# Kernel tuning notes

Measured on AMD Instinct MI355X. Metric: run time of the kernel, lower is better.

The kernel has to match this reference:

```python
import jax, jax.numpy as jnp
from jax import lax

D_MODEL = 1024
BATCH = 2
SEQ = 8192
DEPTH = 2

GRID_W = 64
CTX_LEN = 256
HEAD_DIM = 64
A_Q_HEADS = 6
A_KV_HEADS = 2
WINDOW = 128
BLOCK = 128
B_Q_HEADS = 6
B_KV_HEADS = 2
C_HEADS = 6
NA_KH_MAX = 8
NA_KW = 16
NA_QW = 16
NA_SLAB = NA_QW + NA_KW
N_BRANCH = 3
A_WIDTH = A_Q_HEADS * HEAD_DIM
B_WIDTH = B_Q_HEADS * HEAD_DIM
C_WIDTH = C_HEADS * HEAD_DIM
MLP_HIDDEN = 4 * D_MODEL
ROPE_THETA = 10000.0
NORM_EPS = 1e-6
NEG_INF = -1e30
SPLIT_SIZES = (A_Q_HEADS * HEAD_DIM, A_KV_HEADS * HEAD_DIM, A_KV_HEADS * HEAD_DIM,
               B_Q_HEADS * HEAD_DIM, B_KV_HEADS * HEAD_DIM, B_KV_HEADS * HEAD_DIM,
               C_HEADS * HEAD_DIM, C_HEADS * HEAD_DIM, C_HEADS * HEAD_DIM,
               N_BRANCH * D_MODEL)
IN_COLS = (A_Q_HEADS + 2 * A_KV_HEADS + B_Q_HEADS + 2 * B_KV_HEADS + 3 * C_HEADS) * HEAD_DIM + N_BRANCH * D_MODEL


def rms_norm(x, gain):
    x32 = x.astype(jnp.float32)
    y = x32 * lax.rsqrt(jnp.mean(x32 * x32, axis=-1, keepdims=True) + NORM_EPS)
    return (y * gain.astype(jnp.float32)).astype(x.dtype)


def modulate(h, shift, scale):
    return h * (1 + scale) + shift


def axial_angles(n_tok):
    pos = jnp.arange(n_tok)
    row = (pos // GRID_W).astype(jnp.float32)
    col = (pos % GRID_W).astype(jnp.float32)
    n_freq = HEAD_DIM // 4
    freqs = ROPE_THETA ** (-jnp.arange(n_freq, dtype=jnp.float32) / n_freq)
    ang = jnp.concatenate([row[:, None] * freqs, col[:, None] * freqs], axis=-1)
    return jnp.cos(ang), jnp.sin(ang)


def rope_2d(x, cos, sin):
    xp = x.reshape(x.shape[:-1] + (HEAD_DIM // 2, 2))
    x0, x1 = xp[..., 0], xp[..., 1]
    c = cos[:, None, :].astype(x.dtype)
    s = sin[:, None, :].astype(x.dtype)
    return jnp.stack([x0 * c - x1 * s, x0 * s + x1 * c], axis=-1).reshape(x.shape)


def to_heads(t, n_heads):
    return t.reshape(t.shape[:2] + (n_heads, HEAD_DIM))


def split_cols(p):
    out = []
    start = 0
    for n in SPLIT_SIZES:
        out.append(p[..., start:start + n])
        start += n
    return out


def dense_context_attn(q, k, v, sink):
    bsz, lq, hkv, g, _ = q.shape
    s = jnp.einsum('bqkgd,bmkd->bkgqm', q, k).astype(jnp.float32) * (HEAD_DIM ** -0.5)
    if sink is not None:
        sink_col = jnp.broadcast_to(sink.astype(jnp.float32).reshape(hkv, g)[None, :, :, None, None], s.shape[:-1] + (1,))
        s = jnp.concatenate([s, sink_col], axis=-1)
    p = jax.nn.softmax(s, axis=-1)
    if sink is not None:
        p = p[..., :-1]
    o = jnp.einsum('bkgqm,bmkd->bqkgd', p.astype(v.dtype), v)
    return o.reshape(bsz, lq, hkv * g * HEAD_DIM)


def window_attention_latent(q, k, v, k_ctx, v_ctx, sink):
    bsz, seq = q.shape[:2]
    nb = seq // BLOCK
    g = A_Q_HEADS // A_KV_HEADS
    scale = HEAD_DIM ** -0.5
    qb = q.reshape(bsz, nb, BLOCK, A_KV_HEADS, g, HEAD_DIM)

    def band(t):
        tp = jnp.pad(t, ((0, 0), (BLOCK, BLOCK), (0, 0), (0, 0))).reshape(bsz, nb + 2, BLOCK, A_KV_HEADS, HEAD_DIM)
        return jnp.concatenate([tp[:, :-2], tp[:, 1:-1], tp[:, 2:]], axis=2)

    kb, vb = band(k), band(v)
    blk = jnp.arange(nb) * BLOCK
    qpos = blk[:, None, None] + jnp.arange(BLOCK)[None, :, None]
    kpos = (blk - BLOCK)[:, None, None] + jnp.arange(3 * BLOCK)[None, None, :]
    valid = (jnp.abs(qpos - kpos) <= WINDOW) & (kpos >= 0) & (kpos < seq)
    s_win = jnp.einsum('bnqkgd,bnmkd->bnkgqm', qb, kb).astype(jnp.float32) * scale
    s_win = jnp.where(valid[None, :, None, None], s_win, NEG_INF)
    s_ctx = jnp.einsum('bnqkgd,blkd->bnkgql', qb, k_ctx).astype(jnp.float32) * scale
    sink_col = jnp.broadcast_to(sink.astype(jnp.float32).reshape(A_KV_HEADS, g)[None, None, :, :, None, None], s_win.shape[:-1] + (1,))
    p = jax.nn.softmax(jnp.concatenate([s_win, s_ctx, sink_col], axis=-1), axis=-1)
    n_win = 3 * BLOCK
    n_ctx = k_ctx.shape[1]
    p_win = p[..., :n_win].astype(v.dtype)
    p_ctx = p[..., n_win:n_win + n_ctx].astype(v.dtype)
    o = jnp.einsum('bnkgqm,bnmkd->bnqkgd', p_win, vb) + jnp.einsum('bnkgql,blkd->bnqkgd', p_ctx, v_ctx)
    return o.reshape(bsz, seq, A_WIDTH)


def global_attention_latent(q, k, v, k_ctx, v_ctx):
    bsz, seq = q.shape[:2]
    nb = seq // BLOCK
    g = B_Q_HEADS // B_KV_HEADS
    scale = HEAD_DIM ** -0.5
    k_all = jnp.concatenate([k_ctx, k], axis=1)
    v_all = jnp.concatenate([v_ctx, v], axis=1)
    q_blocks = q.reshape(bsz, nb, BLOCK, B_KV_HEADS, g, HEAD_DIM).swapaxes(0, 1)

    def one_block(qb):
        s = jnp.einsum('bqkgd,bmkd->bkgqm', qb, k_all).astype(jnp.float32) * scale
        p = jax.nn.softmax(s, axis=-1).astype(v_all.dtype)
        return jnp.einsum('bkgqm,bmkd->bqkgd', p, v_all)

    o = lax.map(one_block, q_blocks)
    return o.swapaxes(0, 1).reshape(bsz, seq, B_WIDTH)


def neighbourhood_attention_latent(q, k, v, k_ctx, v_ctx, rpb):
    bsz, seq = q.shape[:2]
    rows = seq // GRID_W
    kh = min(NA_KH_MAX, rows)
    ncb = GRID_W // NA_QW
    scale = HEAD_DIM ** -0.5
    q_g = q.reshape(bsz, rows, ncb, NA_QW, C_HEADS, HEAD_DIM)
    k_g = k.reshape(bsz, rows, GRID_W, C_HEADS, HEAD_DIM)
    v_g = v.reshape(bsz, rows, GRID_W, C_HEADS, HEAD_DIM)
    r = jnp.arange(rows)
    row_start = jnp.clip(r - kh // 2, 0, rows - kh)
    row_idx = row_start[:, None] + jnp.arange(kh)[None, :]
    slab_start = jnp.clip(jnp.arange(ncb) * NA_QW - NA_KW // 2, 0, GRID_W - NA_SLAB)
    col_idx = slab_start[:, None] + jnp.arange(NA_SLAB)[None, :]

    def gather(t):
        return jnp.take(jnp.take(t, col_idx, axis=2), row_idx, axis=1)

    k_blk, v_blk = gather(k_g), gather(v_g)
    q_col = jnp.arange(ncb)[:, None] * NA_QW + jnp.arange(NA_QW)[None, :]
    win_start = jnp.clip(q_col - NA_KW // 2, 0, GRID_W - NA_KW)
    key_col = col_idx[:, None, :]
    col_valid = (key_col >= win_start[..., None]) & (key_col < win_start[..., None] + NA_KW)
    col_off = jnp.clip(key_col - q_col[..., None] + NA_KW - 1, 0, 2 * NA_KW - 2)
    row_off = row_idx - r[:, None] + NA_KH_MAX - 1
    bias = jnp.take(jnp.take(rpb, row_off, axis=1), col_off, axis=3)
    bias = bias.transpose(1, 3, 0, 4, 2, 5).astype(jnp.float32)
    s_nb = jnp.einsum('brcqhd,brkcshd->brchqks', q_g, k_blk).astype(jnp.float32) * scale + bias[None]
    s_nb = jnp.where(col_valid[None, None, :, None, :, None, :], s_nb, NEG_INF)
    s_ctx = jnp.einsum('brcqhd,blhd->brchql', q_g, k_ctx).astype(jnp.float32) * scale
    n_nb = kh * NA_SLAB
    p = jax.nn.softmax(jnp.concatenate([s_nb.reshape(s_nb.shape[:5] + (n_nb,)), s_ctx], axis=-1), axis=-1)
    p_nb = p[..., :n_nb].reshape(s_nb.shape).astype(v.dtype)
    p_ctx = p[..., n_nb:].astype(v.dtype)
    o = jnp.einsum('brchqks,brkcshd->brcqhd', p_nb, v_blk) + jnp.einsum('brchql,blhd->brcqhd', p_ctx, v_ctx)
    return o.reshape(bsz, seq, C_WIDTH)


def gated_merge(o_a, o_b, o_c, gates, w_br_a, w_br_b, w_br_c, w_out):
    g_a, g_b, g_c = jnp.split(gates, N_BRANCH, axis=-1)
    merged = (jax.nn.sigmoid(g_a) * (o_a @ w_br_a)
              + jax.nn.sigmoid(g_b) * (o_b @ w_br_b)
              + jax.nn.sigmoid(g_c) * (o_c @ w_br_c))
    return merged @ w_out


def token_mixer(h_lat, h_ctx, cos, sin, w_in, sink_a, qnorm_b, knorm_b, rpb_c,
                w_br_a, w_br_b, w_br_c, w_out, with_ctx_out):
    qa, ka, va, qb, kb, vb, qc, kc, vc, gates = split_cols(h_lat @ w_in)
    qa_c, ka_c, va_c, qb_c, kb_c, vb_c, qc_c, kc_c, vc_c, gates_c = split_cols(h_ctx @ w_in)
    bsz, n_ctx = h_ctx.shape[:2]
    qa = rope_2d(to_heads(qa, A_Q_HEADS), cos, sin)
    ka = rope_2d(to_heads(ka, A_KV_HEADS), cos, sin)
    va = to_heads(va, A_KV_HEADS)
    ka_c, va_c = to_heads(ka_c, A_KV_HEADS), to_heads(va_c, A_KV_HEADS)
    o_a = window_attention_latent(qa, ka, va, ka_c, va_c, sink_a)
    qb = rope_2d(rms_norm(to_heads(qb, B_Q_HEADS), qnorm_b), cos, sin)
    kb = rope_2d(rms_norm(to_heads(kb, B_KV_HEADS), knorm_b), cos, sin)
    vb = to_heads(vb, B_KV_HEADS)
    kb_c = rms_norm(to_heads(kb_c, B_KV_HEADS), knorm_b)
    vb_c = to_heads(vb_c, B_KV_HEADS)
    o_b = global_attention_latent(qb, kb, vb, kb_c, vb_c)
    qc, kc, vc = to_heads(qc, C_HEADS), to_heads(kc, C_HEADS), to_heads(vc, C_HEADS)
    kc_c, vc_c = to_heads(kc_c, C_HEADS), to_heads(vc_c, C_HEADS)
    o_c = neighbourhood_attention_latent(qc, kc, vc, kc_c, vc_c, rpb_c)
    y_lat = gated_merge(o_a, o_b, o_c, gates, w_br_a, w_br_b, w_br_c, w_out)
    if not with_ctx_out:
        return y_lat, None
    qa_c = to_heads(qa_c, A_Q_HEADS).reshape(bsz, n_ctx, A_KV_HEADS, A_Q_HEADS // A_KV_HEADS, HEAD_DIM)
    o_a_c = dense_context_attn(qa_c, ka_c, va_c, sink_a)
    qb_c = rms_norm(to_heads(qb_c, B_Q_HEADS), qnorm_b).reshape(bsz, n_ctx, B_KV_HEADS, B_Q_HEADS // B_KV_HEADS, HEAD_DIM)
    o_b_c = dense_context_attn(qb_c, kb_c, vb_c, None)
    qc_c = to_heads(qc_c, C_HEADS)[:, :, :, None, :]
    o_c_c = dense_context_attn(qc_c, kc_c, vc_c, None)
    y_ctx = gated_merge(o_a_c, o_b_c, o_c_c, gates_c, w_br_a, w_br_b, w_br_c, w_out)
    return y_lat, y_ctx


def sq_relu_mlp(h, w1, w2):
    a = jax.nn.relu(h @ w1)
    return (a * a) @ w2


def setup_inputs(seed: int = 0) -> dict:
    key = jax.random.key(seed)
    ks = jax.random.split(key, 24)

    def nrm(k, shape, scale):
        return jax.random.normal(k, shape, jnp.float32) * scale

    def gain(k, shape):
        return 1.0 + 0.05 * jax.random.normal(k, shape, jnp.float32)

    return {
        "x": nrm(ks[0], (BATCH, SEQ, D_MODEL), 1.0),
        "c": nrm(ks[1], (BATCH, D_MODEL), 1.0),
        "ctx": nrm(ks[2], (BATCH, CTX_LEN, D_MODEL), 1.0),
        "c_ctx": nrm(ks[3], (D_MODEL,), 1.0),
        "w_ada": nrm(ks[4], (DEPTH, D_MODEL, 6 * D_MODEL), 0.5 * D_MODEL ** -0.5),
        "b_ada": nrm(ks[5], (DEPTH, 6 * D_MODEL), 0.02),
# ... rest of the reference not shown
```

## Files before the change

### kernel.hip

```cpp
#include <hip/hip_runtime.h>
#include <hip/hip_cooperative_groups.h>
#include <cstdio>
#include <cstdint>
namespace cg = cooperative_groups;

namespace pg8 {
#define PG8_LAS __attribute__((address_space(3)))
typedef unsigned short bf16_t;
typedef short bf16x8 __attribute__((ext_vector_type(8)));
typedef float f32x4 __attribute__((ext_vector_type(4)));
typedef unsigned u32x4 __attribute__((ext_vector_type(4)));
constexpr int BM = 256, BK = 64, HALF = 128, HTB = HALF * BK * 2, STAGE_BYTES = 8 * HTB, NXCD = 8, WGM = 8;

__host__ __device__ __forceinline__ int lds_byte(int r, int c) { const int st = (r >> 4) * 2 + (c >> 5), rr = r & 15, cc = c & 31, ob = rr * 64 + cc * 2; return st * 1024 + (ob ^ (((ob >> 9) & 1) << 5)); }
__host__ __device__ __forceinline__ void stage_rc(int b, int& R, int& C) { const int st = b / 1024, sb = b % 1024, swz = sb ^ (((sb >> 9) & 1) << 5); R = (st >> 1) * 16 + swz / 64; C = (st & 1) * 32 + (swz % 64) / 2; }
__host__ __device__ __forceinline__ int perm32(int rho) { const int n = rho >> 4, i = rho & 15; return 8 * (i >> 2) + 4 * n + (i & 3); }

struct Unit { int pm, pn; };
struct Gemm { const bf16_t* A; const bf16_t* Bt; int M, N, K, lda, ldb, a_split; size_t a_stride; };

struct StaticOrder {
    int nM, nN, nwg, G, c;
    __host__ __device__ void init(int M, int N, int G_, int c_) { nM = M / BM; nN = N / BM; nwg = nM * nN; G = G_; c = c_; }
    __host__ __device__ bool next(int i, Unit& u) const {
        const long L = (long)i * G + c; if (L >= nwg) return false;
        int wgid = (int)L; { const int q = nwg / NXCD, r = nwg % NXCD, xcd = wgid % NXCD, off = wgid / NXCD; wgid = (xcd < r ? xcd * (q + 1) : r * (q + 1) + (xcd - r) * q) + off; }
        const int nig = WGM * nN, gid = wgid / nig, fm = gid * WGM, gsz = (nM - fm) < WGM ? (nM - fm) : WGM;
        u.pm = fm + ((wgid % nig) % gsz); u.pn = (wgid % nig) / gsz; return true;
    }
};

__device__ __forceinline__ unsigned cvt_pk_bf16(float lo, float hi) { unsigned r; asm volatile("v_cvt_pk_bf16_f32 %0, %1, %2" : "=v"(r) : "v"(lo), "v"(hi)); return r; }


template <class Epi, class Sched, bool ALIGN_EPI = false, bool SP2 = false>
__device__ __forceinline__ void gemm_phase(PG8_LAS unsigned char* lds, const Gemm g, const Sched& S, const Epi& E) {
    int tid_ = threadIdx.x; asm volatile("" : "+v"(tid_));
    const int tid = tid_, wid = __builtin_amdgcn_readfirstlane(tid >> 6), lane = tid & 63, wr = wid >> 2, wc = wid & 3, fr = lane & 15, fq = lane >> 4;
    const int K = g.K, nt = K / BK;
    unsigned voffA[2], voffB[2];
#pragma unroll
    for (int i = 0; i < 2; ++i) { int R, C; stage_rc(tid * 16 + i * 8192, R, C); const int Rb = Epi::PERM ? ((R & ~31) + perm32(R & 31)) : R;
        voffA[i] = (unsigned)(R * g.lda + C) * 2u; voffB[i] = (unsigned)(Rb * g.ldb + C) * 2u; }
    const size_t kstep = (size_t)(BK * 2);
    const size_t hstepA = (size_t)HALF * g.lda * 2, hstepB = (size_t)HALF * g.ldb * 2;
    const size_t tstepA = 2 * hstepA, tstepB = 2 * hstepB;
    const unsigned ldsw = (unsigned)wid * 1024u;
    const int aoff = lds_byte(wr * 64 + fr, fq * 8), boff = lds_byte(wc * 32 + fr, fq * 8);
#define PG8_SA(b, h) (((b) * 2 + (h)) * HTB)
#define PG8_SB(b, h) ((4 + (b) * 2 + (h)) * HTB)
#define PG8_STAGE(bufoff, gbase, voff) do { _Pragma("unroll") for (int _i = 0; _i < 2; ++_i) \
        __builtin_amdgcn_global_load_lds((const unsigned*)((const char*)(gbase) + (voff)[_i]), (PG8_LAS unsigned*)(lds + (bufoff) + ldsw + _i * 8192), 16, 0, 0); } while (0)
#define PG8_LDA(dst, b, h) do { _Pragma("unroll") for (int m = 0; m < 4; ++m) _Pragma("unroll") for (int k = 0; k < 2; ++k) dst[m][k] = *(const PG8_LAS bf16x8*)(lds + PG8_SA(b, h) + aoff + m * 2048 + k * 1024); } while (0)
#define PG8_LDB(dst, b, h) do { _Pragma("unroll") for (int n = 0; n < 2; ++n) _Pragma("unroll") for (int k = 0; k < 2; ++k) dst[n][k] = *(const PG8_LAS bf16x8*)(lds + PG8_SB(b, h) + boff + n * 2048 + k * 1024); } while (0)
#define PG8_MMA(ai, bj, At, Bt) do { __builtin_amdgcn_s_setprio(1); _Pragma("unroll") for (int m = 0; m < 4; ++m) _Pragma("unroll") for (int n = 0; n < 2; ++n) _Pragma("unroll") for (int k = 0; k < 2; ++k) \
        acc[ai][bj][m][n] = __builtin_amdgcn_mfma_f32_16x16x32_bf16(Bt[n][k], At[m][k], acc[ai][bj][m][n], 0, 0, 0); __builtin_amdgcn_s_setprio(0); } while (0)
#define PG8_WAIT_V(n) asm volatile("s_waitcnt vmcnt(" #n ")" ::: "memory")
#define PG8_WAIT_L(n) asm volatile("s_waitcnt lgkmcnt(" #n ")" ::: "memory")
#define PG8_BAR __builtin_amdgcn_s_barrier()
#define PG8_SCHED __builtin_amdgcn_sched_barrier(0)
#define PG8_ABASE(u) ((const char*)g.A + (size_t)(u).pm * tstepA + (g.a_split ? (size_t)((u).pn / g.a_split) * g.a_stride : (size_t)0))
    Unit cur, nxt; int ui = 0;
    if (!S.next(0, cur)) return;
    f32x4 acc[2][2][4][2];
#pragma unroll
    for (int a = 0; a < 2; ++a)
#pragma unroll
        for (int b = 0; b < 2; ++b)
// ... 22 lines not shown
#pragma unroll 1
        for (int t = 0; t < nt; t += 2) {
            const bool last = (t == nt - 2);
            const char* a1 = cA + (size_t)(t + 1) * kstep;
            const char* a2 = last ? nA : cA + (size_t)(t + 2) * kstep; const char* b2 = last ? nB : cB + (size_t)(t + 2) * kstep;
            const char* a3 = a2 + kstep; const char* b3 = b2 + kstep;
            if constexpr (SP2) {
            PG8_LDB(B0, 0, 0); PG8_LDB(B1, 0, 1); PG8_SCHED; PG8_LDA(At, 0, 0); PG8_STAGE(PG8_SA(1, 1), a1 + hstepA, voffA);
            PG8_WAIT_V(8); PG8_WAIT_L(0); PG8_BAR; PG8_MMA(0, 0, At, B0); PG8_MMA(0, 1, At, B1); PG8_BAR; PG8_SCHED;
            PG8_LDA(At, 0, 1); PG8_STAGE(PG8_SB(0, 0), b2, voffB); PG8_STAGE(PG8_SB(0, 1), b2 + hstepB, voffB); PG8_STAGE(PG8_SA(0, 0), a2, voffA);
            PG8_WAIT_V(8); PG8_WAIT_L(0); PG8_BAR; PG8_MMA(1, 0, At, B0); PG8_MMA(1, 1, At, B1); PG8_BAR; PG8_SCHED;
            PG8_LDB(B0, 1, 0); PG8_LDB(B1, 1, 1); PG8_SCHED; PG8_LDA(At, 1, 0); PG8_STAGE(PG8_SA(0, 1), a2 + hstepA, voffA);
            PG8_WAIT_V(8); PG8_WAIT_L(0); PG8_BAR; PG8_MMA(0, 0, At, B0); PG8_MMA(0, 1, At, B1); PG8_BAR; PG8_SCHED;
            PG8_LDA(At, 1, 1); PG8_STAGE(PG8_SB(1, 0), b3, voffB); PG8_STAGE(PG8_SB(1, 1), b3 + hstepB, voffB); PG8_STAGE(PG8_SA(1, 0), a3, voffA);
            PG8_WAIT_V(8); PG8_WAIT_L(0); PG8_BAR; PG8_MMA(1, 0, At, B0); PG8_MMA(1, 1, At, B1); PG8_BAR; PG8_SCHED;
            } else {
            PG8_LDB(B0, 0, 0); PG8_SCHED; PG8_LDA(At, 0, 0); PG8_STAGE(PG8_SA(1, 1), a1 + hstepA, voffA);
            PG8_WAIT_L(8); PG8_BAR; PG8_WAIT_L(0); PG8_MMA(0, 0, At, B0); PG8_BAR; PG8_SCHED;
            PG8_LDB(B1, 0, 1); PG8_STAGE(PG8_SB(0, 0), b2, voffB);
            PG8_BAR; PG8_WAIT_L(0); PG8_MMA(0, 1, At, B1); PG8_BAR;
            PG8_LDA(At, 0, 1); PG8_STAGE(PG8_SA(0, 0), a2, voffA);
            PG8_BAR; PG8_WAIT_L(0); PG8_MMA(1, 0, At, B0); PG8_BAR; PG8_SCHED;
            PG8_STAGE(PG8_SB(0, 1), b2 + hstepB, voffB);
            PG8_WAIT_V(6); PG8_BAR; PG8_MMA(1, 1, At, B1); PG8_BAR;
            PG8_LDB(B0, 1, 0); PG8_SCHED; PG8_LDA(At, 1, 0); PG8_STAGE(PG8_SA(0, 1), a2 + hstepA, voffA);
            PG8_WAIT_L(8); PG8_BAR; PG8_WAIT_L(0); PG8_MMA(0, 0, At, B0); PG8_BAR; PG8_SCHED;
            PG8_LDB(B1, 1, 1); PG8_STAGE(PG8_SB(1, 0), b3, voffB);
            PG8_BAR; PG8_WAIT_L(0); PG8_MMA(0, 1, At, B1); PG8_BAR;
            PG8_LDA(At, 1, 1); PG8_STAGE(PG8_SA(1, 0), a3, voffA);
            PG8_BAR; PG8_WAIT_L(0); PG8_MMA(1, 0, At, B0); PG8_BAR; PG8_SCHED;
            PG8_STAGE(PG8_SB(1, 1), b3 + hstepB, voffB);
            PG8_WAIT_V(6); PG8_BAR; PG8_MMA(1, 1, At, B1); PG8_BAR;
            }
        }
        if constexpr (ALIGN_EPI) { if (wr == 0) PG8_BAR; }
        E(acc, cur, wr, wc, fr, fq);
        if (!has_next) break;
#pragma unroll
        for (int a = 0; a < 2; ++a)
#pragma unroll
            for (int b = 0; b < 2; ++b)
#pragma unroll
                for (int m = 0; m < 4; ++m)
#pragma unroll
                    for (int n = 0; n < 2; ++n) acc[a][b][m][n] = (f32x4){0.f, 0.f, 0.f, 0.f};
        cur = nxt; cA = nA; cB = nB; ++ui;
        if constexpr (ALIGN_EPI) { if (wr == 1) PG8_BAR; }
    }
    PG8_WAIT_V(0);
    if constexpr (!ALIGN_EPI) { if (wr == 0) PG8_BAR; }
    PG8_BAR;
#undef PG8_SA
#undef PG8_SB
#undef PG8_STAGE
#undef PG8_LDA
#undef PG8_LDB
#undef PG8_MMA
#undef PG8_WAIT_V
#undef PG8_WAIT_L
#undef PG8_BAR
#undef PG8_SCHED
#undef PG8_ABASE
}
}

using pg8::bf16_t; using pg8::f32x4; using pg8::u32x4; using pg8::Unit; using pg8::cvt_pk_bf16;
// ... 53 lines not shown
        for (int bj = 0; bj < 2; ++bj) {
            const int cb = 2 * u.pn + bj;
            if (cb >= 43) continue;
            int mode = 0, pitch = 0, col = 0, radd = 0, nhv = 0, hd = 0; bf16_t* base = nullptr;
            if (cb >= 19) { base = PG; pitch = 3072; col = 128 * (cb - 19) + cin; }
            else if (cb <= 2) { base = Q; pitch = QW; col = 128 * cb + cin; }
            else if (cb == 3) { base = KAB; pitch = 256; col = cin; radd = kroff; }
            else if (cb == 4) { mode = 1; base = VtAB; nhv = 4; hd = cin; }
            else if (cb <= 7) { base = Q; pitch = QW; col = 384 + 128 * (cb - 5) + cin; }
            else if (cb == 8) { base = KAB; pitch = 256; col = 128 + cin; radd = kroff; }
            else if (cb == 9) { mode = 1; base = VtAB; nhv = 4; hd = 128 + cin; }
            else if (cb <= 12) { base = Q; pitch = QW; col = 768 + 128 * (cb - 10) + cin; }
            else if (cb <= 15) { base = KC; pitch = 384; col = 128 * (cb - 13) + cin; radd = kroff; }
            else { mode = 1; base = VtC; nhv = 6; hd = 128 * (cb - 16) + cin; }
#pragma unroll
            for (int ai = 0; ai < 2; ++ai)
#pragma unroll
                for (int m = 0; m < 4; ++m) {
                    const int row = row0 + ai * 128 + m * 16;
                    const f32x4 v0 = acc[ai][bj][m][0], v1 = acc[ai][bj][m][1];
                    u32x4 w; w.x = cvt_pk_bf16(v0[0], v0[1]); w.y = cvt_pk_bf16(v0[2], v0[3]); w.z = cvt_pk_bf16(v1[0], v1[1]); w.w = cvt_pk_bf16(v1[2], v1[3]);
                    if (cb == 9) *(u32x4*)(VB + (size_t)(row + kroff) * 128 + cin) = w;
                    if (mode == 0) { *(u32x4*)(base + (size_t)(row + radd) * pitch + col) = w; }
                    else {
                        bf16_t* p = base + ((size_t)(b * nhv + (hd >> 6)) * 64 + (hd & 63)) * KEYS + (row + kroff - b * KEYS);
                        p[0 * KEYS] = (bf16_t)(w.x & 0xffffu); p[1 * KEYS] = (bf16_t)(w.x >> 16); p[2 * KEYS] = (bf16_t)(w.y & 0xffffu); p[3 * KEYS] = (bf16_t)(w.y >> 16);
                        p[4 * KEYS] = (bf16_t)(w.z & 0xffffu); p[5 * KEYS] = (bf16_t)(w.z >> 16); p[6 * KEYS] = (bf16_t)(w.w & 0xffffu); p[7 * KEYS] = (bf16_t)(w.w >> 16);
                    }
                }
        }
    }
};
__device__ __forceinline__ float bf2f(unsigned h) { return __uint_as_float(h << 16); }
struct EpiGate {
    static constexpr bool PERM = true;
    bf16_t* PG;
    static __device__ __forceinline__ unsigned gate2(unsigned g, float a0, float a1) {
        const float g0 = bf2f(g & 0xffffu), g1 = bf2f(g >> 16);
        const float s0 = __builtin_amdgcn_rcpf(1.0f + __builtin_amdgcn_exp2f(-LOG2E * g0)), s1 = __builtin_amdgcn_rcpf(1.0f + __builtin_amdgcn_exp2f(-LOG2E * g1));
        return cvt_pk_bf16(a0 * s0, a1 * s1);
    }
    __device__ __forceinline__ void operator()(const f32x4 (&acc)[2][2][4][2], const Unit& u, int wr, int wc, int fr, int fq) const {
        const int row0 = u.pm * 256 + wr * 64 + fr, col0 = u.pn * 256 + wc * 32 + 8 * fq;
        bf16_t* pb = PG + (size_t)row0 * 3072 + col0;
#pragma unroll
        for (int ai = 0; ai < 2; ++ai)
#pragma unroll
            for (int m = 0; m < 4; ++m)
#pragma unroll
                for (int bj = 0; bj < 2; ++bj) {
                    u32x4* p = (u32x4*)(pb + (size_t)(ai * 128 + m * 16) * 3072 + bj * 128);
                    const u32x4 gq = *p; const f32x4 v0 = acc[ai][bj][m][0], v1 = acc[ai][bj][m][1];
                    u32x4 w; w.x = gate2(gq.x, v0[0], v0[1]); w.y = gate2(gq.y, v0[2], v0[3]); w.z = gate2(gq.z, v1[0], v1[1]); w.w = gate2(gq.w, v1[2], v1[3]);
                    *p = w;
                    asm volatile("" ::: "memory");
                }
    }
};
template <int ACT  > struct EpiBf16 {
    static constexpr bool PERM = true;
    bf16_t* O; int ldc;
    __device__ __forceinline__ void operator()(const f32x4 (&acc)[2][2][4][2], const Unit& u, int wr, int wc, int fr, int fq) const {
        const int row0 = u.pm * 256 + wr * 64 + fr, col0 = u.pn * 256 + wc * 32 + 8 * fq;
#pragma unroll
        for (int ai = 0; ai < 2; ++ai)
#pragma unroll
            for (int m = 0; m < 4; ++m)
#pragma unroll
                for (int bj = 0; bj < 2; ++bj) {
                    f32x4 v0 = acc[ai][bj][m][0], v1 = acc[ai][bj][m][1];
                    if (ACT == 1) {
#pragma unroll
                        for (int e = 0; e < 4; ++e) { const float a = fmaxf(v0[e], 0.f), c = fmaxf(v1[e], 0.f); v0[e] = a * a; v1[e] = c * c; }
                    }
                    u32x4 w; w.x = cvt_pk_bf16(v0[0], v0[1]); w.y = cvt_pk_bf16(v0[2], v0[3]); w.z = cvt_pk_bf16(v1[0], v1[1]); w.w = cvt_pk_bf16(v1[2], v1[3]);
                    *(u32x4*)(O + (size_t)(row0 + ai * 128 + m * 16) * ldc + col0 + bj * 128) = w;
                }
    }
};
struct EpiF32 {
    static constexpr bool PERM = true;
    float* O; int ldc;
    __device__ __forceinline__ void operator()(const f32x4 (&acc)[2][2][4][2], const Unit& u, int wr, int wc, int fr, int fq) const {
        const int row0 = u.pm * 256 + wr * 64 + fr, col0 = u.pn * 256 + wc * 32 + 8 * fq;
#pragma unroll
        for (int ai = 0; ai < 2; ++ai)
#pragma unroll
            for (int m = 0; m < 4; ++m)
#pragma unroll
                for (int bj = 0; bj < 2; ++bj) {
// ... 6 lines not shown
__device__ __forceinline__ float wave_sum(float v) {
#pragma unroll
    for (int o = 1; o < 64; o <<= 1) v += __shfl_xor(v, o);
    return v;
}
__device__ __forceinline__ unsigned f2bf(float f) { unsigned u = __builtin_bit_cast(unsigned, f); return (u + 0x7fffu + ((u >> 16) & 1u)) >> 16; }
__device__ __forceinline__ unsigned pk2(float lo, float hi) { return f2bf(lo) | (f2bf(hi) << 16); }

__device__ __forceinline__ void transpose_item(const float* W, int K, int N, bf16_t* WT, int ldk, int row_off, int copies, int copy_stride, LAS float* scr, int item, int lane) {
    const int nblk = N / 32, kb = item / nblk, nb = item % nblk, k0 = 64 * kb, n0 = 32 * nb;
#pragma unroll 8
    for (int i = 0; i < 32; ++i) { const int kk = 2 * i + (lane >> 5); scr[kk * 33 + (lane & 31)] = W[(size_t)(k0 + kk) * N + n0 + (lane & 31)]; }
    asm volatile("s_waitcnt lgkmcnt(0)" ::: "memory");
    const int c = lane & 7;
#pragma unroll
    for (int j = 0; j < 4; ++j) { const int n = (lane >> 3) + 8 * j; const LAS float* s = scr + (8 * c) * 33 + n;
        u32x4 o; o.x = pk2(s[0 * 33], s[1 * 33]); o.y = pk2(s[2 * 33], s[3 * 33]); o.z = pk2(s[4 * 33], s[5 * 33]); o.w = pk2(s[6 * 33], s[7 * 33]);
        for (int cc = 0; cc < copies; ++cc) *(u32x4*)(WT + (size_t)(row_off + n0 + n) * ldk + cc * copy_stride + k0 + 8 * c) = o; }
    asm volatile("s_waitcnt lgkmcnt(0)" ::: "memory");
}

struct Args { const float* in[21]; float* out; unsigned char* ws; int pad0, pad1; };
typedef const __attribute__((address_space(4))) Args* KAP;
#define KARGS() ({ KAP p_ = (KAP)__builtin_amdgcn_kernarg_segment_ptr(); asm volatile("" : "+s"(p_)); p_; })

__device__ __forceinline__ void conv_weights(KAP ap, int l, LAS unsigned char* lds, int gw, int NGW, int wave, int lane) {
    unsigned char* ws = ap->ws;
    LAS float* scr = (LAS float*)(lds + wave * 16384);
    constexpr int I_IN = 16 * (NIN / 32), I_BR = 6 * 32, I_OUT = 16 * 32, I_1 = 16 * (FF / 32), I_2 = (FF / 64) * 32;
    constexpr int NITEMS = I_IN + 3 * I_BR + I_OUT + I_1 + I_2;
    for (int it = gw; it < NITEMS; it += NGW) {
        int r = it;
        if (r < I_IN) { transpose_item(ap->in[8] + (size_t)l * DM * NIN, DM, NIN, (bf16_t*)(ws + WS_WIN), DM, 0, 1, 0, scr, r, lane); continue; } r -= I_IN;
        if (r < I_BR) { transpose_item(ap->in[13] + (size_t)l * 384 * DM, 384, DM, (bf16_t*)(ws + WS_WBR), 384, 0, 1, 0, scr, r, lane); continue; } r -= I_BR;
        if (r < I_BR) { transpose_item(ap->in[14] + (size_t)l * 384 * DM, 384, DM, (bf16_t*)(ws + WS_WBR), 384, 1024, 1, 0, scr, r, lane); continue; } r -= I_BR;
        if (r < I_BR) { transpose_item(ap->in[15] + (size_t)l * 384 * DM, 384, DM, (bf16_t*)(ws + WS_WBR), 384, 2048, 1, 0, scr, r, lane); continue; } r -= I_BR;
        if (r < I_OUT) { transpose_item(ap->in[16] + (size_t)l * DM * DM, DM, DM, (bf16_t*)(ws + WS_WOUT), 3072, 0, 3, 1024, scr, r, lane); continue; } r -= I_OUT;
        if (r < I_1) { transpose_item(ap->in[19] + (size_t)l * DM * FF, DM, FF, (bf16_t*)(ws + WS_W1), DM, 0, 1, 0, scr, r, lane); continue; } r -= I_1;
        transpose_item(ap->in[20] + (size_t)l * FF * DM, FF, DM, (bf16_t*)(ws + WS_W2), FF, 0, 1, 0, scr, r, lane);
    }
    u32x4* pad = (u32x4*)(ws + WS_WIN + (size_t)NIN * DM * 2);
    unsigned z0 = 0u; asm volatile("" : "+v"(z0));
    for (int i = gw * 64 + lane; i < (NINP - NIN) * DM * 2 / 16; i += NGW * 64) pad[i] = (u32x4){z0, z0, z0, z0};
}

__device__ __forceinline__ void ada_phase(KAP ap, int gw, int NGW, int lane) {
    float* mods = (float*)(ap->ws + WS_MODS);
    const float* c = ap->in[1]; const float* cc = ap->in[3];
    for (int t = gw; t < DEPTH * 16 * 24; t += NGW) {
        const int l = t / (16 * 24), kc = (t / 24) % 16, jc = t % 24, col = jc * 256 + lane * 4;
        const float* W = ap->in[4] + ((size_t)l * DM + kc * 64) * 6144 + col;
        f32x4 s0 = {0.f, 0.f, 0.f, 0.f}, s1 = s0, s2 = s0;
        for (int k = 0; k < 64; ++k) {
            const f32x4 w = *(const f32x4*)(W + (size_t)k * 6144);
            const float x0 = c[kc * 64 + k], x1 = c[DM + kc * 64 + k], x2 = cc[kc * 64 + k];
            const float a0 = x0 / (1.f + __expf(-x0)), a1 = x1 / (1.f + __expf(-x1)), a2 = x2 / (1.f + __expf(-x2));
            s0 += w * a0; s1 += w * a1; s2 += w * a2;
        }
        if (kc == 0) { const f32x4 bb = *(const f32x4*)(ap->in[5] + (size_t)l * 6144 + col); s0 += bb; s1 += bb; s2 += bb; }
        float* m0 = mods + (size_t)(l * 3) * 6144 + col;
#pragma unroll
        for (int e = 0; e < 4; ++e) { atomicAdd(m0 + e, s0[e]); atomicAdd(m0 + 6144 + e, s1[e]); atomicAdd(m0 + 2 * 6144 + e, s2[e]); }
    }
}

__device__ __forceinline__ void row_phase(int gw, int NGW, int lane, int nrows, const float* Y, const float* gainY, const float* modsG, int gate_off,
                                          const float* rin_lat, const float* rin_ctx, float* rout_lat, float* rout_ctx,
                                          bf16_t* H, const float* gainH, const float* modsH, int shift_off, int scale_off) {
    for (int m = gw; m < nrows; m += NGW) {
        const int v = m < MLAT ? (m >> 13) : 2;
        const size_t roff = m < MLAT ? (size_t)m * DM : (size_t)(m - MLAT) * DM;
        const f32x4* xr = (const f32x4*)((m < MLAT ? rin_lat : rin_ctx) + roff) + lane;
        f32x4 x[4];
#pragma unroll
        for (int j = 0; j < 4; ++j) x[j] = xr[64 * j];
        if (Y) {
            const f32x4* yr = (const f32x4*)(Y + (size_t)m * DM) + lane;
            f32x4 y[4]; float ss = 0.f;
#pragma unroll
            for (int j = 0; j < 4; ++j) { y[j] = yr[64 * j]; ss += (y[j].x * y[j].x + y[j].y * y[j].y) + (y[j].z * y[j].z + y[j].w * y[j].w); }
            const float rstd = rsqrtf(wave_sum(ss) * (1.f / DM) + EPS);
            const f32x4* gy = (const f32x4*)gainY + lane; const f32x4* gt = (const f32x4*)(modsG + (size_t)v * 6144 + gate_off) + lane;
            f32x4* ro = (f32x4*)((m < MLAT ? rout_lat : rout_ctx) + roff) + lane;
#pragma unroll
            for (int j = 0; j < 4; ++j) { x[j] = x[j] + gt[64 * j] * (y[j] * rstd * gy[64 * j]); ro[64 * j] = x[j]; }
        }
        if (H) {
            float ss = 0.f;
#pragma unroll
            for (int j = 0; j < 4; ++j) ss += (x[j].x * x[j].x + x[j].y * x[j].y) + (x[j].z * x[j].z + x[j].w * x[j].w);
            const float rstd = rsqrtf(wave_sum(ss) * (1.f / DM) + EPS);
            const f32x4* gh = (const f32x4*)gainH + lane; const f32x4* sh = (const f32x4*)(modsH + (size_t)v * 6144 + shift_off) + lane; const f32x4* sc = (const f32x4*)(modsH + (size_t)v * 6144 + scale_off) + lane;
            u32x2* ho = (u32x2*)(H + (size_t)m * DM) + lane;
#pragma unroll
            for (int j = 0; j < 4; ++j) { const f32x4 h = (x[j] * rstd * gh[64 * j]) * (sc[64 * j] + 1.0f) + sh[64 * j]; u32x2 w; w.x = pk2(h.x, h.y); w.y = pk2(h.z, h.w); ho[64 * j] = w; }
        }
    }
}

__device__ __forceinline__ void post_phase(KAP ap, int l, int gw, int NGW, int lane) {
    bf16_t* Q = (bf16_t*)(ap->ws + WS_Q); bf16_t* KAB = (bf16_t*)(ap->ws + WS_KAB);
    const float* rope = (const float*)(ap->ws + WS_ROPE);
    const float* qn = ap->in[10] + l * 64; const float* kn = ap->in[11] + l * 64;
    const int p = lane & 31, hh = lane >> 5;
    for (int m = gw; m < MALL; m += NGW) {
        const bool lat = m < MLAT; const int s = m & (SEQ - 1);
        float cs = 1.f, sn = 0.f;
        if (lat) { const int pos = p < 16 ? (s >> 6) : (s & 63); const float* t = rope + (pos * 16 + (p & 15)) * 2; cs = t[0]; sn = t[1]; }
        const int kr = lat ? m + 256 * (m >> 13) + 256 : ((m - MLAT) >> 8) * KEYS + ((m - MLAT) & 255);
#pragma unroll 1
        for (int it = 0; it < 11; ++it) {
            const int head = it * 2 + hh;
            unsigned* ptr; bool norm, rot, scl; const float* gn;
// ... 54 lines not shown
  kf[6]=*(const __attribute__((address_space(3))) bf16x8*)(kp+6144); kf[7]=*(const __attribute__((address_space(3))) bf16x8*)(kp+6656);
}
__device__ __forceinline__ void kload2(bf16x8*kf,lds_cptr kp,int j){ kf[2*j]=*(const __attribute__((address_space(3))) bf16x8*)(kp+j*2048); kf[2*j+1]=*(const __attribute__((address_space(3))) bf16x8*)(kp+j*2048+512); }
__device__ __forceinline__ s16x4 vtr(lds_cptr p){ return __builtin_bit_cast(s16x4,__builtin_amdgcn_ds_read_tr16_b64_v4i16((__attribute__((address_space(3))) v4i16_t*)p)); }
__device__ __forceinline__ float rowmax(const f32x16&p0,const f32x16&p1){
  float a=max3f(p0[0],p0[1],p1[0]),b=max3f(p0[2],p0[3],p1[1]);a=max3f(a,p1[2],p1[3]);
  #pragma unroll
  for(int r=4;r<16;r+=4){a=max3f(a,p0[r],p0[r+1]);b=max3f(b,p0[r+2],p0[r+3]);a=max3f(a,p1[r],p1[r+1]);b=max3f(b,p1[r+2],p1[r+3]);}
  const float m=max2f(a,b);
  auto rr=__builtin_amdgcn_permlane32_swap(__float_as_uint(m),__float_as_uint(m),false,false);
  return max2f(__uint_as_float(rr[0]),__uint_as_float(rr[1]));
}
__device__ __forceinline__ void pv(f32x16*o,int vb,bf16x8 pa0,bf16x8 pa1,bf16x8 pa2,bf16x8 pa3){
  #pragma unroll
  for(int d0=0;d0<2;++d0){s16x4 lo[4],hi[4];
    #pragma unroll
    for(int ks=0;ks<4;++ks){
      asm volatile("ds_read_b64_tr_b16 %0,%1 offset:%c2":"=&v"(lo[ks]):"v"(vb),"i"(d0*4096+ks*1024):"memory");
      asm volatile("ds_read_b64_tr_b16 %0,%1 offset:%c2":"=&v"(hi[ks]):"v"(vb),"i"(d0*4096+ks*1024+512):"memory");}
    asm volatile("s_waitcnt lgkmcnt(0)":::"memory");SBAR();
    #define PK(k) (bf16x8){lo[k][0],lo[k][1],lo[k][2],lo[k][3],hi[k][0],hi[k][1],hi[k][2],hi[k][3]}
    o[d0]=__builtin_amdgcn_mfma_f32_32x32x16_bf16(pa0,PK(0),o[d0],0,0,0);
    o[d0]=__builtin_amdgcn_mfma_f32_32x32x16_bf16(pa1,PK(1),o[d0],0,0,0);
    o[d0]=__builtin_amdgcn_mfma_f32_32x32x16_bf16(pa2,PK(2),o[d0],0,0,0);
    o[d0]=__builtin_amdgcn_mfma_f32_32x32x16_bf16(pa3,PK(3),o[d0],0,0,0);
    #undef PK
  }
}

#ifndef ATTN_STORE16
#define ATTN_STORE16(p,v) (*(u32x4*)(p)=(v))
#endif
template<int THRL> __device__ __forceinline__ void attn_unit(const bf16*Qb,const bf16*__restrict__ Kh,const bf16*__restrict__ Vh,bf16*Ob,int NT,char*shm){
  const int tid=threadIdx.x,lane=tid&63,r32=lane&31,hi=lane>>5; const int wid=__builtin_amdgcn_readfirstlane(tid>>6);
  const bf16*Qw=Qb+(long)(wid*QBLK)*QP;
  const unsigned lds0=(unsigned)(uintptr_t)shm;
  float*wsf=(float*)(shm+LDS_WS)+wid*64;
  const bf16*ksrc=Kh+(long)lane*KP+wid*8;
  const bf16*vsrc=Vh+(long)(16*(wid&3)+(lane>>2))*VP+(wid>>2)*32+(lane&3)*8;
  const unsigned kdst=lds0+LDS_K+wid*1024, vdst=lds0+LDS_V+wid*1024;
  #define DMA_K(t,slot) glds16(ksrc+(long)(t)*KVBLK*KP,(unsigned)__builtin_amdgcn_readfirstlane(kdst+(slot)))
  #define DMA_V(t,slot) glds16(vsrc+(long)(t)*KVBLK*VP,(unsigned)__builtin_amdgcn_readfirstlane(vdst+(slot)))
  const int vb0=(int)(lds0+LDS_V)+((lane>>4)&1)*32+(lane&3)*8+(4*hi+((lane&15)>>2))*64;
  const char*Kbase=shm+LDS_K; bf16x8 kf[8];
  const lds_cptr shm3=(lds_cptr)shm; const lds_cptr kp0=shm3+LDS_K+hi*1024+r32*16; const lds_cptr vp0=shm3+LDS_V+((lane>>4)&1)*32+(lane&3)*8+(4*hi+((lane&15)>>2))*64;
  DMA_K(0,0);DMA_V(0,0);DMA_K(1,SLOTB);
  bf16x8 qr[4];
  #pragma unroll
  for(int d0=0;d0<4;++d0)qr[d0]=*reinterpret_cast<const bf16x8*>(&Qw[(long)r32*QP+d0*16+hi*8]);
  float mhat=0.f,l_reg=0.f;f32x16 o[2];o[0]=f32x16{};o[1]=f32x16{};
  #define CMASK(P0,P1,t) do{}while(0)
  bool resc=false;
  #define START(P0,P1) do{ const float rm=rowmax(P0,P1); resc=false; \
    { const float dl=rm; mhat=fadd_s(mhat,dl); \
      _Pragma("unroll") for(int r=0;r<16;++r){P0[r]=fsub_s(P0[r],dl);P1[r]=fsub_s(P1[r],dl);} } \
    _Pragma("unroll") for(int r=0;r<16;++r)P0[r]=__builtin_amdgcn_exp2f(P0[r]); }while(0)
  #define RESC() do{ if(resc){ asm volatile("s_waitcnt lgkmcnt(0)":::"memory"); \
      _Pragma("unroll") for(int d_=0;d_<2;++d_) _Pragma("unroll") for(int r=0;r<16;++r)o[d_][r]*=wsf[crow(r,hi)]; } }while(0)
  f32x16 pA0,pA1,pB0,pB1;
  int sl_prev=0,sl_cur=0,sl_next=SLOTB;
  #define ROT() do{sl_prev=sl_cur;sl_cur=sl_next;sl_next=(sl_next==(NSLOT-1)*SLOTB)?0:sl_next+SLOTB;}while(0)
  DMA_K(2,2*SLOTB);
  WAIT_BAR(3);
  qkt(pA0,pA1,Kbase,qr,r32,hi);asm volatile("s_nop 15\n\ts_nop 7":"+v"(pA0),"+v"(pA1));CMASK(pA0,pA1,0);
  START(pA0,pA1);
  _Pragma("unroll") for(int r=0;r<16;++r)pA1[r]=__builtin_amdgcn_exp2f(pA1[r]);
  WAIT_BAR(0);
// ... 287 lines not shown
        const int MX = last ? MLAT : MALL;
        int bidl = blockIdx.x, Gl = gridDim.x; asm volatile("" : "+s"(bidl), "+s"(Gl));
#define MODL() (MODS() + (size_t)l * 3 * 6144)
        {
            pg8::Gemm g{(const bf16_t*)(WSP() + WS_R1), (const bf16_t*)(WSP() + WS_WIN), MALL, NINP, DM, DM, DM, 0, 0};
            pg8::StaticOrder S; S.init(MALL, NINP, Gl, bidl);
            EpiScatter E{(bf16_t*)(WSP() + WS_Q), (bf16_t*)(WSP() + WS_KAB), (bf16_t*)(WSP() + WS_KC), (bf16_t*)(WSP() + WS_VTAB), (bf16_t*)(WSP() + WS_VTC), (bf16_t*)(WSP() + WS_PG), (bf16_t*)(WSP() + WS_VB)};
            pg8::gemm_phase<EpiScatter, pg8::StaticOrder, true, true>(lds, g, S, E);
        }
        GRID_BAR();
        post_phase(KARGS(), l, gw, NGW, LANE());
        GRID_BAR();
        {
            KAP ap = KARGS(); const int lane = LANE();
            for (int uid = blockIdx.x; uid < 384; uid += G) {
                const int qb = uid & 31, bh = uid >> 5, b = bh / 6, h = bh % 6;
                const attn_body::bf16* Qb = (const attn_body::bf16*)(WSP() + WS_Q) + (size_t)(b * SEQ + qb * 256) * QW + (6 + h) * 64;
                const attn_body::bf16* Kh = (const attn_body::bf16*)(WSP() + WS_KAB) + (size_t)b * KEYS * 256 + 128 + (h / 3) * 64;
                const attn_body::bf16* Vh = (const attn_body::bf16*)(WSP() + WS_VB) + (size_t)b * KEYS * 128 + (h / 3) * 64;
                attn_body::attn_unit<8>(Qb, Kh, Vh, (attn_body::bf16*)Qb, KEYS / 64, (char*)lds_raw);
            }
            const int ntask = 6144 + (last ? 0 : 288);
            unsigned* ctr = CTL() + 64 * l;
            for (;;) {
                int t = 0;
                if (lane == 0) t = (int)atomicAdd(ctr, 1u);
                t = __builtin_amdgcn_readfirstlane(t);
                if (t >= ntask) break;
                attn_task(ap, l, t, lane);
            }
        }
        GRID_BAR();
        {
            pg8::Gemm g{(const bf16_t*)(WSP() + WS_Q), (const bf16_t*)(WSP() + WS_WBR), MX, 3072, 384, QW, 384, 4, (size_t)384 * 2};
            pg8::StaticOrder S; S.init(MX, 3072, Gl, bidl);
            EpiGate E{(bf16_t*)(WSP() + WS_PG)};
            pg8::gemm_phase<EpiGate, pg8::StaticOrder, true, true>(lds, g, S, E);
        }
        GRID_BAR();
        {
            pg8::Gemm g{(const bf16_t*)(WSP() + WS_PG), (const bf16_t*)(WSP() + WS_WOUT), MX, DM, 3072, 3072, 3072, 0, 0};
            pg8::StaticOrder S; S.init(MX, DM, Gl, bidl);
            EpiF32 E{(float*)(WSP() + WS_Y), DM};
            pg8::gemm_phase<EpiF32, pg8::StaticOrder, true, true>(lds, g, S, E);
        }
        GRID_BAR();
        { KAP ap = KARGS();
          row_phase(gw, NGW, LANE(), MX, (const float*)(WSP() + WS_Y), ap->in[7] + l * DM, MODL(), 2048,
                  l == 0 ? ap->in[0] : ap->out, l == 0 ? ap->in[2] : (const float*)(WSP() + WS_XC), ap->out, (float*)(WSP() + WS_XC),
                  (bf16_t*)(WSP() + WS_Q), ap->in[17] + l * DM, MODL(), 3072, 4096); }
        GRID_BAR();
        {
            pg8::Gemm g{(const bf16_t*)(WSP() + WS_Q), (const bf16_t*)(WSP() + WS_W1), MX, FF, DM, DM, DM, 0, 0};
            pg8::StaticOrder S; S.init(MX, FF, Gl, bidl);
            EpiBf16<1> E{(bf16_t*)(WSP() + WS_A), FF};
            pg8::gemm_phase<EpiBf16<1>, pg8::StaticOrder, true, true>(lds, g, S, E);
        }
        GRID_BAR();
        {
            pg8::Gemm g{(const bf16_t*)(WSP() + WS_A), (const bf16_t*)(WSP() + WS_W2), MX, DM, FF, FF, FF, 0, 0};
            pg8::StaticOrder S; S.init(MX, DM, Gl, bidl);
            EpiF32 E{(float*)(WSP() + WS_Y2), DM};
            pg8::gemm_phase<EpiF32, pg8::StaticOrder, true, true>(lds, g, S, E);
        }
        GRID_BAR();
        if (!last) {
            { KAP ap = KARGS();
              row_phase(gw, NGW, LANE(), MX, (const float*)(WSP() + WS_Y2), ap->in[18] + l * DM, MODL(), 5120,
                      ap->out, (const float*)(WSP() + WS_XC), ap->out, (float*)(WSP() + WS_XC),
                      (bf16_t*)(WSP() + WS_R1), ap->in[6] + (l + 1) * DM, MODL() + 3 * 6144, 0, 1024); }
            conv_weights(KARGS(), l + 1, (LAS unsigned char*)lds_raw, gw, NGW, wave, LANE());
            GRID_BAR();
        } else {
            { KAP ap = KARGS();
              row_phase(gw, NGW, LANE(), MX, (const float*)(WSP() + WS_Y2), ap->in[18] + l * DM, MODL(), 5120,
                      ap->out, (const float*)(WSP() + WS_XC), ap->out, (float*)(WSP() + WS_XC),
                      nullptr, nullptr, nullptr, 0, 0); }
        }
    }
}

extern "C" void kernel_launch(void* const* d_in, const int* in_sizes, int n_in, void* d_out, int out_size, void* d_ws, size_t ws_size, hipStream_t stream) {
    static int grid = 0;
    if (grid == 0) {
        if (n_in != 21 || out_size != MLAT * DM || ws_size < WS_END) { fprintf(stderr, "kernel_launch: unexpected shapes (n_in %d, out %d, ws %zu need %zu)\n", n_in, out_size, ws_size, (size_t)WS_END); grid = -1; return; }
        int dev = 0, cus = 0, per_cu = 0;
        if (hipGetDevice(&dev) != hipSuccess || hipDeviceGetAttribute(&cus, hipDeviceAttributeMultiprocessorCount, dev) != hipSuccess) { grid = -1; return; }
        if (hipFuncSetAttribute((const void*)fwd_mega, hipFuncAttributeMaxDynamicSharedMemorySize, LDS_BYTES) != hipSuccess) { fprintf(stderr, "kernel_launch: hipFuncSetAttribute failed\n"); grid = -1; return; }
        if (hipOccupancyMaxActiveBlocksPerMultiprocessor(&per_cu, (const void*)fwd_mega, 512, LDS_BYTES) != hipSuccess || per_cu < 1) { fprintf(stderr, "kernel_launch: occupancy query says %d blocks per CU\n", per_cu); grid = -1; return; }
        grid = cus;
    }
    if (grid < 0) return;
    (void)hipMemsetAsync((char*)d_ws + WS_CTL, 0, CTL_ZERO_BYTES, stream);
    Args a{};
    for (int i = 0; i < 21; ++i) a.in[i] = (const float*)d_in[i];
    a.out = (float*)d_out; a.ws = (unsigned char*)d_ws;
    void* args[] = {&a};
    hipError_t e = hipLaunchCooperativeKernel((const void*)fwd_mega, dim3(grid), dim3(512), args, LDS_BYTES, stream);
    if (e != hipSuccess) fprintf(stderr, "cooperative launch failed: %s (grid %d)\n", hipGetErrorString(e), grid);
}
```

Baseline: 2.644 ms.

## Sum gated branch projections in-GEMM and shrink output projection to K=1024

The branch projection GEMM used to write three 1024-wide gated branch outputs (N=3072), and the output projection then reduced over K=3072. It now runs one GEMM over the concatenated branch activations with K split into three segments. After each segment the accumulator is gated and added to a running bf16 sum, so the output projection only needs K=1024 and the weight transpose layout changes to match. The output-projection and MLP-down results are also stored as bf16 instead of f32 to halve epilogue and row-phase traffic. The cost is extra bf16 rounding of the partial sums and outputs, plus mid-loop epilogue stalls.

```diff
diff --git a/kernel.hip b/kernel.hip
--- a/kernel.hip
+++ b/kernel.hip
@@ -33,7 +33,7 @@
 __device__ __forceinline__ unsigned cvt_pk_bf16(float lo, float hi) { unsigned r; asm volatile("v_cvt_pk_bf16_f32 %0, %1, %2" : "=v"(r) : "v"(lo), "v"(hi)); return r; }
 
 
-template <class Epi, class Sched, bool ALIGN_EPI = false, bool SP2 = false>
+template <class Epi, class Sched, bool ALIGN_EPI = false, bool SP2 = false, int SEG = 0>
 __device__ __forceinline__ void gemm_phase(PG8_LAS unsigned char* lds, const Gemm g, const Sched& S, const Epi& E) {
     int tid_ = threadIdx.x; asm volatile("" : "+v"(tid_));
     const int tid = tid_, wid = __builtin_amdgcn_readfirstlane(tid >> 6), lane = tid & 63, wr = wid >> 2, wc = wid & 3, fr = lane & 15, fq = lane >> 4;
@@ -122,6 +122,19 @@
             PG8_STAGE(PG8_SB(1, 1), b3 + hstepB, voffB);
             PG8_WAIT_V(6); PG8_BAR; PG8_MMA(1, 1, At, B1); PG8_BAR;
             }
+            if constexpr (SEG > 0) {
+                if (!last && (t + 2) % SEG == 0) {
+                    E.segment(acc, (t + 2) / SEG - 1, cur, wr, wc, fr, fq);
+#pragma unroll
+                    for (int a = 0; a < 2; ++a)
+#pragma unroll
+                        for (int b = 0; b < 2; ++b)
+#pragma unroll
+                            for (int m = 0; m < 4; ++m)
+#pragma unroll
+                                for (int n = 0; n < 2; ++n) acc[a][b][m][n] = (f32x4){0.f, 0.f, 0.f, 0.f};
+                }
+            }
         }
         if constexpr (ALIGN_EPI) { if (wr == 0) PG8_BAR; }
         E(acc, cur, wr, wc, fr, fq);
@@ -241,15 +254,15 @@
     }
 };
 __device__ __forceinline__ float bf2f(unsigned h) { return __uint_as_float(h << 16); }
-struct EpiGate {
+struct EpiGateSum {
     static constexpr bool PERM = true;
     bf16_t* PG;
-    static __device__ __forceinline__ unsigned gate2(unsigned g, float a0, float a1) {
+    static __device__ __forceinline__ unsigned gate2(unsigned g, unsigned sprev, float a0, float a1) {
         const float g0 = bf2f(g & 0xffffu), g1 = bf2f(g >> 16);
         const float s0 = __builtin_amdgcn_rcpf(1.0f + __builtin_amdgcn_exp2f(-LOG2E * g0)), s1 = __builtin_amdgcn_rcpf(1.0f + __builtin_amdgcn_exp2f(-LOG2E * g1));
-        return cvt_pk_bf16(a0 * s0, a1 * s1);
-    }
-    __device__ __forceinline__ void operator()(const f32x4 (&acc)[2][2][4][2], const Unit& u, int wr, int wc, int fr, int fq) const {
+        return cvt_pk_bf16(a0 * s0 + bf2f(sprev & 0xffffu), a1 * s1 + bf2f(sprev >> 16));
+    }
+    __device__ __forceinline__ void segment(const f32x4 (&acc)[2][2][4][2], int br, const Unit& u, int wr, int wc, int fr, int fq) const {
         const int row0 = u.pm * 256 + wr * 64 + fr, col0 = u.pn * 256 + wc * 32 + 8 * fq;
         bf16_t* pb = PG + (size_t)row0 * 3072 + col0;
 #pragma unroll
@@ -259,12 +272,15 @@
 #pragma unroll
                 for (int bj = 0; bj < 2; ++bj) {
                     u32x4* p = (u32x4*)(pb + (size_t)(ai * 128 + m * 16) * 3072 + bj * 128);
-                    const u32x4 gq = *p; const f32x4 v0 = acc[ai][bj][m][0], v1 = acc[ai][bj][m][1];
-                    u32x4 w; w.x = gate2(gq.x, v0[0], v0[1]); w.y = gate2(gq.y, v0[2], v0[3]); w.z = gate2(gq.z, v1[0], v1[1]); w.w = gate2(gq.w, v1[2], v1[3]);
+                    const u32x4 gq = *(const u32x4*)((const bf16_t*)p + br * 1024);
+                    u32x4 sp = {0u, 0u, 0u, 0u}; if (br > 0) sp = *p;
+                    const f32x4 v0 = acc[ai][bj][m][0], v1 = acc[ai][bj][m][1];
+                    u32x4 w; w.x = gate2(gq.x, sp.x, v0[0], v0[1]); w.y = gate2(gq.y, sp.y, v0[2], v0[3]); w.z = gate2(gq.z, sp.z, v1[0], v1[1]); w.w = gate2(gq.w, sp.w, v1[2], v1[3]);
                     *p = w;
                     asm volatile("" ::: "memory");
                 }
     }
+    __device__ __forceinline__ void operator()(const f32x4 (&acc)[2][2][4][2], const Unit& u, int wr, int wc, int fr, int fq) const { segment(acc, 2, u, wr, wc, fr, fq); }
 };
 template <int ACT  > struct EpiBf16 {
     static constexpr bool PERM = true;
@@ -337,10 +353,10 @@
     for (int it = gw; it < NITEMS; it += NGW) {
         int r = it;
         if (r < I_IN) { transpose_item(ap->in[8] + (size_t)l * DM * NIN, DM, NIN, (bf16_t*)(ws + WS_WIN), DM, 0, 1, 0, scr, r, lane); continue; } r -= I_IN;
-        if (r < I_BR) { transpose_item(ap->in[13] + (size_t)l * 384 * DM, 384, DM, (bf16_t*)(ws + WS_WBR), 384, 0, 1, 0, scr, r, lane); continue; } r -= I_BR;
-        if (r < I_BR) { transpose_item(ap->in[14] + (size_t)l * 384 * DM, 384, DM, (bf16_t*)(ws + WS_WBR), 384, 1024, 1, 0, scr, r, lane); continue; } r -= I_BR;
-        if (r < I_BR) { transpose_item(ap->in[15] + (size_t)l * 384 * DM, 384, DM, (bf16_t*)(ws + WS_WBR), 384, 2048, 1, 0, scr, r, lane); continue; } r -= I_BR;
-        if (r < I_OUT) { transpose_item(ap->in[16] + (size_t)l * DM * DM, DM, DM, (bf16_t*)(ws + WS_WOUT), 3072, 0, 3, 1024, scr, r, lane); continue; } r -= I_OUT;
+        if (r < I_BR) { transpose_item(ap->in[13] + (size_t)l * 384 * DM, 384, DM, (bf16_t*)(ws + WS_WBR), 1152, 0, 1, 0, scr, r, lane); continue; } r -= I_BR;
+        if (r < I_BR) { transpose_item(ap->in[14] + (size_t)l * 384 * DM, 384, DM, (bf16_t*)(ws + WS_WBR) + 384, 1152, 0, 1, 0, scr, r, lane); continue; } r -= I_BR;
+        if (r < I_BR) { transpose_item(ap->in[15] + (size_t)l * 384 * DM, 384, DM, (bf16_t*)(ws + WS_WBR) + 768, 1152, 0, 1, 0, scr, r, lane); continue; } r -= I_BR;
+        if (r < I_OUT) { transpose_item(ap->in[16] + (size_t)l * DM * DM, DM, DM, (bf16_t*)(ws + WS_WOUT), DM, 0, 1, 0, scr, r, lane); continue; } r -= I_OUT;
         if (r < I_1) { transpose_item(ap->in[19] + (size_t)l * DM * FF, DM, FF, (bf16_t*)(ws + WS_W1), DM, 0, 1, 0, scr, r, lane); continue; } r -= I_1;
         transpose_item(ap->in[20] + (size_t)l * FF * DM, FF, DM, (bf16_t*)(ws + WS_W2), FF, 0, 1, 0, scr, r, lane);
     }
@@ -369,7 +385,7 @@
     }
 }
 
-__device__ __forceinline__ void row_phase(int gw, int NGW, int lane, int nrows, const float* Y, const float* gainY, const float* modsG, int gate_off,
+__device__ __forceinline__ void row_phase(int gw, int NGW, int lane, int nrows, const bf16_t* Y, const float* gainY, const float* modsG, int gate_off,
                                           const float* rin_lat, const float* rin_ctx, float* rout_lat, float* rout_ctx,
                                           bf16_t* H, const float* gainH, const float* modsH, int shift_off, int scale_off) {
     for (int m = gw; m < nrows; m += NGW) {
@@ -380,10 +396,10 @@
 #pragma unroll
         for (int j = 0; j < 4; ++j) x[j] = xr[64 * j];
         if (Y) {
-            const f32x4* yr = (const f32x4*)(Y + (size_t)m * DM) + lane;
+            const u32x2* yr = (const u32x2*)(Y + (size_t)m * DM) + lane;
             f32x4 y[4]; float ss = 0.f;
 #pragma unroll
-            for (int j = 0; j < 4; ++j) { y[j] = yr[64 * j]; ss += (y[j].x * y[j].x + y[j].y * y[j].y) + (y[j].z * y[j].z + y[j].w * y[j].w); }
+            for (int j = 0; j < 4; ++j) { const u32x2 yw = yr[64 * j]; y[j] = (f32x4){bf2f(yw.x & 0xffffu), bf2f(yw.x >> 16), bf2f(yw.y & 0xffffu), bf2f(yw.y >> 16)}; ss += (y[j].x * y[j].x + y[j].y * y[j].y) + (y[j].z * y[j].z + y[j].w * y[j].w); }
             const float rstd = rsqrtf(wave_sum(ss) * (1.f / DM) + EPS);
             const f32x4* gy = (const f32x4*)gainY + lane; const f32x4* gt = (const f32x4*)(modsG + (size_t)v * 6144 + gate_off) + lane;
             f32x4* ro = (f32x4*)((m < MLAT ? rout_lat : rout_ctx) + roff) + lane;
@@ -504,7 +520,8 @@
 #define ATTN_STORE16(p,v) (*(u32x4*)(p)=(v))
 #endif
 template<int THRL> __device__ __forceinline__ void attn_unit(const bf16*Qb,const bf16*__restrict__ Kh,const bf16*__restrict__ Vh,bf16*Ob,int NT,char*shm){
-  const int tid=threadIdx.x,lane=tid&63,r32=lane&31,hi=lane>>5; const int wid=__builtin_amdgcn_readfirstlane(tid>>6);
+  int tid_l=threadIdx.x; asm volatile("":"+v"(tid_l));
+  const int tid=tid_l,lane=tid&63,r32=lane&31,hi=lane>>5; const int wid=__builtin_amdgcn_readfirstlane(tid>>6);
   const bf16*Qw=Qb+(long)(wid*QBLK)*QP;
   const unsigned lds0=(unsigned)(uintptr_t)shm;
   float*wsf=(float*)(shm+LDS_WS)+wid*64;
@@ -858,21 +875,21 @@
         }
         GRID_BAR();
         {
-            pg8::Gemm g{(const bf16_t*)(WSP() + WS_Q), (const bf16_t*)(WSP() + WS_WBR), MX, 3072, 384, QW, 384, 4, (size_t)384 * 2};
-            pg8::StaticOrder S; S.init(MX, 3072, Gl, bidl);
-            EpiGate E{(bf16_t*)(WSP() + WS_PG)};
-            pg8::gemm_phase<EpiGate, pg8::StaticOrder, true, true>(lds, g, S, E);
+            pg8::Gemm g{(const bf16_t*)(WSP() + WS_Q), (const bf16_t*)(WSP() + WS_WBR), MX, DM, QW, QW, QW, 0, 0};
+            pg8::StaticOrder S; S.init(MX, DM, Gl, bidl);
+            EpiGateSum E{(bf16_t*)(WSP() + WS_PG)};
+            pg8::gemm_phase<EpiGateSum, pg8::StaticOrder, true, true, 6>(lds, g, S, E);
         }
         GRID_BAR();
         {
-            pg8::Gemm g{(const bf16_t*)(WSP() + WS_PG), (const bf16_t*)(WSP() + WS_WOUT), MX, DM, 3072, 3072, 3072, 0, 0};
+            pg8::Gemm g{(const bf16_t*)(WSP() + WS_PG), (const bf16_t*)(WSP() + WS_WOUT), MX, DM, DM, 3072, DM, 0, 0};
             pg8::StaticOrder S; S.init(MX, DM, Gl, bidl);
-            EpiF32 E{(float*)(WSP() + WS_Y), DM};
-            pg8::gemm_phase<EpiF32, pg8::StaticOrder, true, true>(lds, g, S, E);
+            EpiBf16<0> E{(bf16_t*)(WSP() + WS_Y), DM};
+            pg8::gemm_phase<EpiBf16<0>, pg8::StaticOrder, true, true>(lds, g, S, E);
         }
         GRID_BAR();
         { KAP ap = KARGS();
-          row_phase(gw, NGW, LANE(), MX, (const float*)(WSP() + WS_Y), ap->in[7] + l * DM, MODL(), 2048,
+          row_phase(gw, NGW, LANE(), MX, (const bf16_t*)(WSP() + WS_Y), ap->in[7] + l * DM, MODL(), 2048,
                   l == 0 ? ap->in[0] : ap->out, l == 0 ? ap->in[2] : (const float*)(WSP() + WS_XC), ap->out, (float*)(WSP() + WS_XC),
                   (bf16_t*)(WSP() + WS_Q), ap->in[17] + l * DM, MODL(), 3072, 4096); }
         GRID_BAR();
@@ -886,20 +903,20 @@
         {
             pg8::Gemm g{(const bf16_t*)(WSP() + WS_A), (const bf16_t*)(WSP() + WS_W2), MX, DM, FF, FF, FF, 0, 0};
             pg8::StaticOrder S; S.init(MX, DM, Gl, bidl);
-            EpiF32 E{(float*)(WSP() + WS_Y2), DM};
-            pg8::gemm_phase<EpiF32, pg8::StaticOrder, true, true>(lds, g, S, E);
+            EpiBf16<0> E{(bf16_t*)(WSP() + WS_Y2), DM};
+            pg8::gemm_phase<EpiBf16<0>, pg8::StaticOrder, true, true>(lds, g, S, E);
         }
         GRID_BAR();
         if (!last) {
             { KAP ap = KARGS();
-              row_phase(gw, NGW, LANE(), MX, (const float*)(WSP() + WS_Y2), ap->in[18] + l * DM, MODL(), 5120,
+              row_phase(gw, NGW, LANE(), MX, (const bf16_t*)(WSP() + WS_Y2), ap->in[18] + l * DM, MODL(), 5120,
                       ap->out, (const float*)(WSP() + WS_XC), ap->out, (float*)(WSP() + WS_XC),
                       (bf16_t*)(WSP() + WS_R1), ap->in[6] + (l + 1) * DM, MODL() + 3 * 6144, 0, 1024); }
             conv_weights(KARGS(), l + 1, (LAS unsigned char*)lds_raw, gw, NGW, wave, LANE());
             GRID_BAR();
         } else {
             { KAP ap = KARGS();
-              row_phase(gw, NGW, LANE(), MX, (const float*)(WSP() + WS_Y2), ap->in[18] + l * DM, MODL(), 5120,
+              row_phase(gw, NGW, LANE(), MX, (const bf16_t*)(WSP() + WS_Y2), ap->in[18] + l * DM, MODL(), 5120,
                       ap->out, (const float*)(WSP() + WS_XC), ap->out, (float*)(WSP() + WS_XC),
                       nullptr, nullptr, nullptr, 0, 0); }
         }
```

Result: faster. 2.550 ms (-3.6%).
